# Kernel tuning notes

Measured on AMD Instinct MI355X. Metric: run time of the kernel, lower is better.

The kernel has to match this reference:

```python
"""Hybrid streaming-encoder trunk: DEPTH sandwich-normed layers, each a single mixer sub-layer built from three parallel branches on the same RMS-normed input.
Branches: (A) chunked gMLP spatial gating, (B) Griffin RG-LRU after a causal depthwise conv, (C) cross-attention into memory tokens.
Each branch is SiLU-gated, projected to D_MODEL, merged by per-channel sigmoid gates, then passed through one output projection.
Inputs: x (BATCH, SEQ, D_MODEL) float32, mem (BATCH, MEM_LEN, D_MODEL) float32, per-layer parameters stacked on a leading DEPTH axis.
Output: (BATCH, SEQ, D_MODEL).
"""
import jax, jax.numpy as jnp
from jax import lax

D_MODEL = 1024
BATCH = 8
SEQ = 4096
DEPTH = 4

CHUNK = 64
GMLP_BLOCK = 128
GMLP_GROUPS = 8
GMLP_WIDTH = D_MODEL
GMLP_GROUP_DIM = GMLP_WIDTH // GMLP_GROUPS
LRU_WIDTH = D_MODEL
LRU_HEADS = 8
LRU_HEAD_DIM = LRU_WIDTH // LRU_HEADS
LRU_C = 8.0
CONV_WIDTH = 4
MEM_LEN = 256
MEM_HEADS = 4
MEM_HEAD_DIM = D_MODEL // MEM_HEADS
MEM_WIDTH = MEM_HEADS * MEM_HEAD_DIM
N_BRANCH = 3
EPS = 1e-6
IN_SPLITS = (GMLP_WIDTH, GMLP_WIDTH, GMLP_WIDTH, LRU_WIDTH, LRU_WIDTH, MEM_WIDTH, MEM_WIDTH, N_BRANCH * D_MODEL)
IN_WIDTH = sum(IN_SPLITS)


def _rmsnorm(x, g):
    xf = x.astype(jnp.float32)
    y = xf * lax.rsqrt(jnp.mean(xf * xf, axis=-1, keepdims=True) + EPS)
    return (y * g.astype(jnp.float32)).astype(x.dtype)


def _layernorm(x, g, b):
    xf = x.astype(jnp.float32)
    mu = jnp.mean(xf, axis=-1, keepdims=True)
    var = jnp.mean(jnp.square(xf - mu), axis=-1, keepdims=True)
    y = (xf - mu) * lax.rsqrt(var + EPS)
    return (y * g.astype(jnp.float32) + b.astype(jnp.float32)).astype(x.dtype)


def _split_columns(z):
    idx, acc = [], 0
    for w in IN_SPLITS[:-1]:
        acc += w
        idx.append(acc)
    return jnp.split(z, idx, axis=-1)


def _gmlp_spatial(u, v, ln_g, ln_b, ws, bs):
    b, s, _ = u.shape
    n = s // GMLP_BLOCK
    vn = _layernorm(v, ln_g, ln_b).reshape(b, n, GMLP_BLOCK, GMLP_GROUPS, GMLP_GROUP_DIM)
    chunk_id = jnp.arange(GMLP_BLOCK) // CHUNK
    mask = chunk_id[:, None] >= chunk_id[None, :]
    w = jnp.where(mask[None], ws, jnp.zeros_like(ws))
    sv = jnp.einsum('gij,bnjgc->bnigc', w, vn) + jnp.transpose(bs)[None, None, :, :, None]
    return u * sv.reshape(b, s, GMLP_WIDTH)


def _rg_lru(xb, conv_w, conv_b, wr, br, wi, bi, lam):
    b, s, _ = xb.shape
    xp = jnp.pad(xb, ((0, 0), (CONV_WIDTH - 1, 0), (0, 0)))
    xc = conv_b + sum(xp[:, k:k + s] * conv_w[k] for k in range(CONV_WIDTH))
    xh = xc.reshape(b, s, LRU_HEADS, LRU_HEAD_DIM)
    r = jax.nn.sigmoid(jnp.einsum('bshc,hcd->bshd', xh, wr).reshape(b, s, LRU_WIDTH) + br)
    i = jax.nn.sigmoid(jnp.einsum('bshc,hcd->bshd', xh, wi).reshape(b, s, LRU_WIDTH) + bi)
    log_a = -LRU_C * r.astype(jnp.float32) * jax.nn.softplus(-lam.astype(jnp.float32))
    a = jnp.exp(log_a)
    mult = jnp.sqrt(-jnp.expm1(2.0 * log_a))
    u = mult * (i * xc).astype(jnp.float32)

    def combine(left, right):
        a1, h1 = left
        a2, h2 = right
        return a1 * a2, a2 * h1 + h2

    _, h = lax.associative_scan(combine, (a, u), axis=1)
    return h.astype(xb.dtype)


def _mem_attention(q, k, v):
    b, s, _ = q.shape
    qh = q.reshape(b, s, MEM_HEADS, MEM_HEAD_DIM)
    kh = k.reshape(b, MEM_LEN, MEM_HEADS, MEM_HEAD_DIM)
    vh = v.reshape(b, MEM_LEN, MEM_HEADS, MEM_HEAD_DIM)
    scores = jnp.einsum('bshd,bmhd->bhsm', qh, kh).astype(jnp.float32) * (MEM_HEAD_DIM ** -0.5)
    p = jax.nn.softmax(scores, axis=-1).astype(v.dtype)
    return jnp.einsum('bhsm,bmhd->bshd', p, vh).reshape(b, s, MEM_WIDTH)


def setup_inputs(seed: int = 0) -> dict:
    key = jax.random.key(seed)
    ks = jax.random.split(key, 32)

    def nrm(k, shape, scale):
        return jax.random.normal(k, shape, jnp.float32) * scale

    L = DEPTH
    u_a = jax.random.uniform(ks[20], (L, LRU_WIDTH), jnp.float32, 0.9, 0.999)
    a_base = u_a ** (1.0 / LRU_C)
    lru_lambda = jnp.log(a_base) - jnp.log1p(-a_base)
    return {
        'x': nrm(ks[0], (BATCH, SEQ, D_MODEL), 1.0),
        'mem': nrm(ks[1], (BATCH, MEM_LEN, D_MODEL), 1.0),
        'mem_norm_g': 1.0 + nrm(ks[2], (D_MODEL,), 0.05),
        'pre_norm_g': 1.0 + nrm(ks[3], (L, D_MODEL), 0.05),
        'post_norm_g': 1.0 + nrm(ks[4], (L, D_MODEL), 0.05),
        'w_in': nrm(ks[5], (L, D_MODEL, IN_WIDTH), D_MODEL ** -0.5),
        'gmlp_ln_g': 1.0 + nrm(ks[6], (L, GMLP_WIDTH), 0.05),
        'gmlp_ln_b': nrm(ks[7], (L, GMLP_WIDTH), 0.02),
        'gmlp_ws': nrm(ks[8], (L, GMLP_GROUPS, GMLP_BLOCK, GMLP_BLOCK), GMLP_BLOCK ** -0.5),
        'gmlp_bs': 1.0 + nrm(ks[9], (L, GMLP_GROUPS, GMLP_BLOCK), 0.05),
        'conv_w': nrm(ks[10], (L, CONV_WIDTH, LRU_WIDTH), CONV_WIDTH ** -0.5),
        'conv_b': nrm(ks[11], (L, LRU_WIDTH), 0.02),
        'lru_wr': nrm(ks[12], (L, LRU_HEADS, LRU_HEAD_DIM, LRU_HEAD_DIM), LRU_HEAD_DIM ** -0.5),
        'lru_br': nrm(ks[13], (L, LRU_WIDTH), 0.02),
        'lru_wi': nrm(ks[14], (L, LRU_HEADS, LRU_HEAD_DIM, LRU_HEAD_DIM), LRU_HEAD_DIM ** -0.5),
        'lru_bi': nrm(ks[15], (L, LRU_WIDTH), 0.02),
        'lru_lambda': lru_lambda,
        'w_kv': nrm(ks[16], (L, D_MODEL, 2 * MEM_WIDTH), D_MODEL ** -0.5),
        'w_pa': nrm(ks[17], (L, GMLP_WIDTH, D_MODEL), GMLP_WIDTH ** -0.5),
        'w_pb': nrm(ks[18], (L, LRU_WIDTH, D_MODEL), LRU_WIDTH ** -0.5),
        'w_pc': nrm(ks[19], (L, MEM_WIDTH, D_MODEL), MEM_WIDTH ** -0.5),
        'w_out': nrm(ks[21], (L, D_MODEL, D_MODEL), D_MODEL ** -0.5),
    }


def reference(x, mem, mem_norm_g, pre_norm_g, post_norm_g, w_in, gmlp_ln_g, gmlp_ln_b, gmlp_ws, gmlp_bs,
              conv_w, conv_b, lru_wr, lru_br, lru_wi, lru_bi, lru_lambda, w_kv, w_pa, w_pb, w_pc, w_out):
    b, s, _ = x.shape
    mem_n = _rmsnorm(mem, mem_norm_g)
    for l in range(DEPTH):
        h = _rmsnorm(x, pre_norm_g[l])
        z = h @ w_in[l]
        u, v, g_a, xb, g_b, q, g_c, merge_logits = _split_columns(z)
        y_a = _gmlp_spatial(u, v, gmlp_ln_g[l], gmlp_ln_b[l], gmlp_ws[l], gmlp_bs[l]) * jax.nn.silu(g_a)
        y_b = _rg_lru(xb, conv_w[l], conv_b[l], lru_wr[l], lru_br[l], lru_wi[l], lru_bi[l], lru_lambda[l]) * jax.nn.silu(g_b)
        k_m, v_m = jnp.split(mem_n @ w_kv[l], 2, axis=-1)
        y_c = _mem_attention(q, k_m, v_m) * jax.nn.silu(g_c)
        gates = jax.nn.sigmoid(merge_logits).reshape(b, s, N_BRANCH, D_MODEL)
        merged = (gates[:, :, 0] * (y_a @ w_pa[l])
                  + gates[:, :, 1] * (y_b @ w_pb[l])
                  + gates[:, :, 2] * (y_c @ w_pc[l]))
        x = x + _rmsnorm(merged @ w_out[l], post_norm_g[l])
    return x
```

## Files before the change

### kernel.hip

```cpp
#include <hip/hip_runtime.h>
#include <hip/hip_cooperative_groups.h>
#include <cstdio>
#include <cstdint>
namespace cg = cooperative_groups;

#ifndef MK_MULTI
#define MK_MULTI 0
#endif

#ifndef DBL
#define DBL 0
#endif
#ifndef DRYM
#define DRYM 0
#endif
#ifndef PH_MASK
#define PH_MASK 0x3FF
#endif
#define LAS __attribute__((address_space(3)))
typedef unsigned short bf16_t;
typedef short bf16x8 __attribute__((ext_vector_type(8)));
typedef short s16x4 __attribute__((ext_vector_type(4)));
typedef float f32x4 __attribute__((ext_vector_type(4)));
typedef float f32x2 __attribute__((ext_vector_type(2)));
// ... 87 lines not shown
#define PG8_STAGE(bufoff, gbase, voff) do { _Pragma("unroll") for (int _i = 0; _i < 2; ++_i) \
        __builtin_amdgcn_global_load_lds((const unsigned*)((const char*)(gbase) + (voff)[_i]), (LAS unsigned*)(lds + (bufoff) + ldsw + _i * 8192), 16, 0, 0); } while (0)
#define PG8_LDA(dst, b, h) do { _Pragma("unroll") for (int m = 0; m < 4; ++m) _Pragma("unroll") for (int k = 0; k < 2; ++k) dst[m][k] = *(const LAS bf16x8*)(lds + PG8_SA(b, h) + aoff + m * 2048 + k * 1024); } while (0)
#define PG8_LDB(dst, b, h) do { _Pragma("unroll") for (int n = 0; n < 2; ++n) _Pragma("unroll") for (int k = 0; k < 2; ++k) dst[n][k] = *(const LAS bf16x8*)(lds + PG8_SB(b, h) + boff + n * 2048 + k * 1024); } while (0)
#define PG8_MMA(ai, bj, At, Bt) do { __builtin_amdgcn_s_setprio(1); _Pragma("unroll") for (int m = 0; m < 4; ++m) _Pragma("unroll") for (int n = 0; n < 2; ++n) _Pragma("unroll") for (int k = 0; k < 2; ++k) \
        acc[ai][bj][m][n] = __builtin_amdgcn_mfma_f32_16x16x32_bf16(Bt[n][k], At[m][k], acc[ai][bj][m][n], 0, 0, 0); __builtin_amdgcn_s_setprio(0); } while (0)
#define PG8_WAIT_V(n) asm volatile("s_waitcnt vmcnt(" #n ")" ::: "memory")
#define PG8_WAIT_L(n) asm volatile("s_waitcnt lgkmcnt(" #n ")" ::: "memory")
#define PG8_BAR __builtin_amdgcn_s_barrier()
#define PG8_SCHED __builtin_amdgcn_sched_barrier(0)
    Unit cur, nxt; int ui = 0;
    if (!S.next(0, cur)) return;
    f32x4 acc[2][2][4][2];
#pragma unroll
    for (int a = 0; a < 2; ++a)
#pragma unroll
        for (int b = 0; b < 2; ++b)
#pragma unroll
            for (int m = 0; m < 4; ++m)
#pragma unroll
                for (int n = 0; n < 2; ++n) acc[a][b][m][n] = (f32x4){0.f, 0.f, 0.f, 0.f};
    bf16x8 At[4][2], B0[2][2], B1[2][2];
    const char* cA = cur.A; const char* cB = cur.B;
    PG8_STAGE(PG8_SB(0, 0), cB, voffB); PG8_STAGE(PG8_SB(0, 1), cB + hstepB, voffB); PG8_STAGE(PG8_SA(0, 0), cA, voffA); PG8_STAGE(PG8_SA(0, 1), cA + hstep, voffA);
    if (wr == 1) PG8_BAR;
    PG8_WAIT_V(2); PG8_BAR;
    PG8_STAGE(PG8_SB(1, 0), cB + kstep, voffB); PG8_STAGE(PG8_SA(1, 0), cA + kstep, voffA); PG8_STAGE(PG8_SB(1, 1), cB + hstepB + kstep, voffB);
    PG8_WAIT_V(6); PG8_BAR;
    for (;;) {
        const bool has_next = S.next(ui + 1, nxt);
        const char* nA = has_next ? nxt.A : cA; const char* nB = has_next ? nxt.B : cB;
        for (int t = 0; t < nt; t += 2) {
            const bool last = (t == nt - 2);
            const char* a1 = cA + (size_t)(t + 1) * kstep;
            const char* a2 = last ? nA : cA + (size_t)(t + 2) * kstep; const char* b2 = last ? nB : cB + (size_t)(t + 2) * kstep;
            const char* a3 = a2 + kstep; const char* b3 = b2 + kstep;
            PG8_LDB(B0, 0, 0); PG8_LDB(B1, 0, 1); PG8_SCHED; PG8_LDA(At, 0, 0); PG8_STAGE(PG8_SA(1, 1), a1 + hstep, voffA);
            PG8_WAIT_V(8); PG8_WAIT_L(0); PG8_BAR; PG8_MMA(0, 0, At, B0); PG8_MMA(0, 1, At, B1); PG8_BAR; PG8_SCHED;
            PG8_LDA(At, 0, 1); PG8_STAGE(PG8_SB(0, 0), b2, voffB); PG8_STAGE(PG8_SB(0, 1), b2 + hstepB, voffB); PG8_STAGE(PG8_SA(0, 0), a2, voffA);
            PG8_WAIT_V(8); PG8_WAIT_L(0); PG8_BAR; PG8_MMA(1, 0, At, B0); PG8_MMA(1, 1, At, B1); PG8_BAR; PG8_SCHED;
            PG8_LDB(B0, 1, 0); PG8_LDB(B1, 1, 1); PG8_SCHED; PG8_LDA(At, 1, 0); PG8_STAGE(PG8_SA(0, 1), a2 + hstep, voffA);
            PG8_WAIT_V(8); PG8_WAIT_L(0); PG8_BAR; PG8_MMA(0, 0, At, B0); PG8_MMA(0, 1, At, B1); PG8_BAR; PG8_SCHED;
            PG8_LDA(At, 1, 1); PG8_STAGE(PG8_SB(1, 0), b3, voffB); PG8_STAGE(PG8_SB(1, 1), b3 + hstepB, voffB); PG8_STAGE(PG8_SA(1, 0), a3, voffA);
            PG8_WAIT_V(8); PG8_WAIT_L(0); PG8_BAR; PG8_MMA(1, 0, At, B0); PG8_MMA(1, 1, At, B1); PG8_BAR; PG8_SCHED;
        }
        if constexpr (ALIGN_EPI) { if (wr == 0) PG8_BAR; }
        bool zero = true;
        if constexpr (!Epi::AFTER_DRAIN) zero = E(acc, cur, wr, wc, fr, fq);
        if (!has_next) break;
        if (zero) {
#pragma unroll
            for (int a = 0; a < 2; ++a)
#pragma unroll
                for (int b = 0; b < 2; ++b)
#pragma unroll
                    for (int m = 0; m < 4; ++m)
#pragma unroll
                        for (int n = 0; n < 2; ++n) acc[a][b][m][n] = (f32x4){0.f, 0.f, 0.f, 0.f};
        }
        cur = nxt; cA = nA; cB = nB; ++ui;
        if constexpr (ALIGN_EPI) { if (wr == 1) PG8_BAR; }
    }
    PG8_WAIT_V(0);
    if constexpr (!ALIGN_EPI) { if (wr == 0) PG8_BAR; }
    PG8_BAR;
    if constexpr (Epi::AFTER_DRAIN) E.fused(acc, cur, wr, wc, fr, fq, lds, wid, lane);
#undef PG8_SA
#undef PG8_SB
#undef PG8_STAGE
#undef PG8_LDA
#undef PG8_LDB
#undef PG8_MMA
#undef PG8_WAIT_V
#undef PG8_WAIT_L
#undef PG8_BAR
#undef PG8_SCHED
}

struct EpiBf16 {
    static constexpr bool PERM = true, AFTER_DRAIN = false;
    bf16_t* O; int ldc; size_t split_stride; int split; const float* rowss; float* lnp;
    __device__ __forceinline__ bool operator()(f32x4 (&acc)[2][2][4][2], const Unit& u, int wr, int wc, int fr, int fq) const {
        const int row0 = u.r0 + wr * 64 + fr, pn = u.c0 >> 8;
        const bool paired = pn < 8, vtile = (pn >> 2) == 2, gtile = (pn >> 2) == 4 || (pn >> 2) == 6;
        const int slot = paired ? 0 : (pn < 12 ? 1 : (pn >> 2));
        bf16_t* base = O + (size_t)slot * split_stride;
        const int col0 = paired ? (pn * 128 + wc * 32 + 8 * fq) : ((pn & 3) * 256 + wc * 64 + 8 * fq);
#pragma unroll
        for (int ai = 0; ai < 2; ++ai)
#pragma unroll
            for (int m = 0; m < 4; ++m) { bf16_t* rowp = base + (size_t)(row0 + ai * HALF + m * 16) * ldc + col0;
                float rs = 1.0f; if (rowss) { const f32x4 q = *(const f32x4*)(rowss + (size_t)(row0 + ai * HALF + m * 16) * 4); rs = __builtin_amdgcn_rsqf((((q.x + q.y) + q.z) + q.w) * (1.0f / D) + EPS); }
                if (paired) {
                    const f32x4 u0 = acc[ai][0][m][0] * rs, u1 = acc[ai][0][m][1] * rs, g0 = acc[ai][1][m][0] * rs, g1 = acc[ai][1][m][1] * rs;
                    u32x4 w; w.x = cvt_pk_bf16(u0[0] * silu(g0[0]), u0[1] * silu(g0[1])); w.y = cvt_pk_bf16(u0[2] * silu(g0[2]), u0[3] * silu(g0[3]));
                    w.z = cvt_pk_bf16(u1[0] * silu(g1[0]), u1[1] * silu(g1[1])); w.w = cvt_pk_bf16(u1[2] * silu(g1[2]), u1[3] * silu(g1[3]));
                    *(u32x4*)rowp = w;
                } else {
                    float ls = 0.f, lq = 0.f;
#pragma unroll
                    for (int bj = 0; bj < 2; ++bj) { f32x4 v0 = acc[ai][bj][m][0] * rs, v1 = acc[ai][bj][m][1] * rs;
                        if (gtile) { v0 = (f32x4){silu(v0[0]), silu(v0[1]), silu(v0[2]), silu(v0[3])}; v1 = (f32x4){silu(v1[0]), silu(v1[1]), silu(v1[2]), silu(v1[3])}; }
                        if (vtile) { ls += ((v0[0] + v0[1]) + (v0[2] + v0[3])) + ((v1[0] + v1[1]) + (v1[2] + v1[3]));
                            lq += ((v0[0] * v0[0] + v0[1] * v0[1]) + (v0[2] * v0[2] + v0[3] * v0[3])) + ((v1[0] * v1[0] + v1[1] * v1[1]) + (v1[2] * v1[2] + v1[3] * v1[3])); }
                        u32x4 w; w.x = cvt_pk_bf16(v0[0], v0[1]); w.y = cvt_pk_bf16(v0[2], v0[3]); w.z = cvt_pk_bf16(v1[0], v1[1]); w.w = cvt_pk_bf16(v1[2], v1[3]);
                        *(u32x4*)(rowp + bj * 32) = w; }
                    if (vtile) {
                        ls += __shfl_xor(ls, 16); ls += __shfl_xor(ls, 32); lq += __shfl_xor(lq, 16); lq += __shfl_xor(lq, 32);
                        if (fq == 0) *(f32x2*)(lnp + ((size_t)(row0 + ai * HALF + m * 16) * 16 + (pn & 3) * 4 + wc) * 2) = (f32x2){ls, lq}; } } }
        return true;
    }
};
struct EpiKV {
    static constexpr bool PERM = true, AFTER_DRAIN = false;
    bf16_t* KM; bf16_t* VT;
    __device__ __forceinline__ bool operator()(f32x4 (&acc)[2][2][4][2], const Unit& u, int wr, int wc, int fr, int fq) const {
        const int l = u.aux >> 1, isv = u.aux & 1; const int ldc = isv ? MROWS : D;
        bf16_t* base = (isv ? VT : KM) + (size_t)l * MROWS * D;
        const int row0 = u.r0 + wr * 64 + fr, col0 = u.c0 + wc * 64 + 8 * fq;
#pragma unroll
        for (int ai = 0; ai < 2; ++ai)
#pragma unroll
            for (int m = 0; m < 4; ++m) { bf16_t* rowp = base + (size_t)(row0 + ai * HALF + m * 16) * ldc + col0;
#pragma unroll
                for (int bj = 0; bj < 2; ++bj) { const f32x4 v0 = acc[ai][bj][m][0], v1 = acc[ai][bj][m][1];
                    u32x4 w; w.x = cvt_pk_bf16(v0[0], v0[1]); w.y = cvt_pk_bf16(v0[2], v0[3]); w.z = cvt_pk_bf16(v1[0], v1[1]); w.w = cvt_pk_bf16(v1[2], v1[3]);
                    *(u32x4*)(rowp + bj * 32) = w; } }
        return true;
    }
};
struct EpiF32 {
    static constexpr bool PERM = false, AFTER_DRAIN = false;
    float* C;
    __device__ __forceinline__ bool operator()(f32x4 (&acc)[2][2][4][2], const Unit& u, int wr, int wc, int fr, int fq) const {
        const int row0 = u.r0 + wr * 64 + fr, col0 = u.c0 + wc * 32 + 4 * fq;
#pragma unroll
        for (int ai = 0; ai < 2; ++ai)
#pragma unroll
            for (int m = 0; m < 4; ++m) { float* rowp = C + (size_t)(row0 + ai * HALF + m * 16) * D + col0;
#pragma unroll
                for (int bj = 0; bj < 2; ++bj)
#pragma unroll
                    for (int n = 0; n < 2; ++n) *(f32x4*)(rowp + bj * HALF + n * 16) = acc[ai][bj][m][n]; }
        return true;
    }
};

struct EpiOutNorm {
    static constexpr bool PERM = false, AFTER_DRAIN = true;
    const float* xsrc; float* xdst; bf16_t* H; const float* gpost; const float* gpre; float* slot1; float* slot2; unsigned* cnt; unsigned want;
    __device__ __forceinline__ bool operator()(f32x4 (&acc)[2][2][4][2], const Unit& u, int wr, int wc, int fr, int fq) const { return true; }
    __device__ __forceinline__ void fused(f32x4 (&acc)[2][2][4][2], const Unit& u, int wr, int wc, int fr, int fq, LAS unsigned char* lds, int wid, int lane) const {
        const int row0 = u.r0 + wr * 64 + fr, col0 = u.c0 + wc * 32 + 4 * fq, pn = u.c0 >> 8, tid = wid * 64 + lane;
        LAS float* P = (LAS float*)lds;
#pragma unroll
        for (int ai = 0; ai < 2; ++ai)
#pragma unroll
            for (int m = 0; m < 4; ++m) { float sq = 0.f;
#pragma unroll
                for (int bj = 0; bj < 2; ++bj)
#pragma unroll
                    for (int n = 0; n < 2; ++n) { const f32x4 v = acc[ai][bj][m][n]; sq += (v[0] * v[0] + v[1] * v[1]) + (v[2] * v[2] + v[3] * v[3]); }
                sq += __shfl_xor(sq, 16); sq += __shfl_xor(sq, 32);
                if (fq == 0) P[(ai * HALF + wr * 64 + m * 16 + fr) * 4 + wc] = sq; }
        asm volatile("s_waitcnt lgkmcnt(0)" ::: "memory"); __builtin_amdgcn_s_barrier(); asm volatile("" ::: "memory");
        if (tid < 256) { const f32x4 q = *(const LAS f32x4*)(P + tid * 4); __hip_atomic_store(slot1 + (size_t)(u.r0 + tid) * 4 + pn, ((q.x + q.y) + q.z) + q.w, __ATOMIC_RELAXED, __HIP_MEMORY_SCOPE_AGENT); }
        asm volatile("s_waitcnt vmcnt(0) lgkmcnt(0)" ::: "memory"); __builtin_amdgcn_s_barrier(); asm volatile("" ::: "memory");
        unsigned* pc = cnt + 64 * (u.r0 >> 8);
        if (wid == 0) {
            if (lane == 0) __hip_atomic_fetch_add(pc, 1u, __ATOMIC_RELAXED, __HIP_MEMORY_SCOPE_AGENT);
            unsigned sp = 0;
            while ((unsigned)__builtin_amdgcn_readfirstlane(__hip_atomic_load(pc, __ATOMIC_RELAXED, __HIP_MEMORY_SCOPE_AGENT)) < want) { __builtin_amdgcn_s_sleep(1); if (++sp > (1u << 22)) break; }
            __builtin_amdgcn_fence(__ATOMIC_ACQUIRE, "agent");
            asm volatile("s_waitcnt vmcnt(0)" ::: "memory"); }
        asm volatile("" ::: "memory"); __builtin_amdgcn_s_barrier(); asm volatile("" ::: "memory");
        f32x4 gp[2][2], gq[2][2];
#pragma unroll
        for (int bj = 0; bj < 2; ++bj)
#pragma unroll
            for (int n = 0; n < 2; ++n) { gp[bj][n] = *(const f32x4*)(gpost + col0 + bj * HALF + n * 16); gq[bj][n] = H ? *(const f32x4*)(gpre + col0 + bj * HALF + n * 16) : (f32x4){0.f, 0.f, 0.f, 0.f}; }
#pragma unroll
        for (int ai = 0; ai < 2; ++ai)
#pragma unroll
            for (int m = 0; m < 4; ++m) { const int row = row0 + ai * HALF + m * 16; const size_t off = (size_t)row * D + col0;
                const float t0 = __hip_atomic_load(slot1 + (size_t)row * 4 + 0, __ATOMIC_RELAXED, __HIP_MEMORY_SCOPE_AGENT), t1 = __hip_atomic_load(slot1 + (size_t)row * 4 + 1, __ATOMIC_RELAXED, __HIP_MEMORY_SCOPE_AGENT),
// ... 212 lines not shown
        for (int i = 0; i < 16; ++i) { ar[i] = 0.f; ai[i] = 0.f; }
#pragma unroll
        for (int s = 0; s < 8; ++s) { const bf16x8 a = *(const LAS bf16x8*)(lds + LR_XA + (tb * 32 + l31) * 272 + (16 * s + 8 * hh) * 2);
            ar = __builtin_amdgcn_mfma_f32_32x32x16_bf16(a, wr_f[s], ar, 0, 0, 0); ai = __builtin_amdgcn_mfma_f32_32x32x16_bf16(a, wi_f[s], ai, 0, 0, 0); }
#pragma unroll
        for (int i = 0; i < 16; ++i) { const int t = tb * 32 + crow(i, hh);
            const float r = sigm(ar[i] + br), ig = sigm(ai[i] + bi);
            const float la = -c8 * r; const float a0 = fexp(la);
            const float dr = bflo(cvt_pk_bf16(one_minus_exp(la, a0, wser), 0.f));
            const float a = 1.0f - dr; const float mult = __builtin_amdgcn_sqrtf(fmaxf(dr * (2.0f - dr), 0.f));
            const float xcv = UU[t * 128 + dl];
            const unsigned pk = cvt_pk_bf16(dr, mult * ig * xcv);
            UA[t * 128 + dl] = a; UU[t * 128 + dl] = bfhi(pk);
            if (PASS == 1) *(unsigned*)((char*)lau + ((size_t)(row0 + tb * 32 + (i & 3) + 8 * (i >> 2)) * D * 4) + lauoff) = pk; }
        __syncthreads();
        { const int d = tid & 127, seg = tid >> 7; float A = 1.f, H = 0.f;
#pragma unroll
          for (int t = 0; t < 16; ++t) { const float a = UA[(seg * 16 + t) * 128 + d], uu = UU[(seg * 16 + t) * 128 + d]; H = a * H + uu; A *= a; }
          SEG[(seg * 128 + d) * 2] = A; SEG[(seg * 128 + d) * 2 + 1] = H;
          __syncthreads();
          const int cb = tile & 1; float cA = CAR[(cb * 128 + d) * 2], cH = CAR[(cb * 128 + d) * 2 + 1];
          for (int s2 = 0; s2 < seg; ++s2) { const float a2 = SEG[(s2 * 128 + d) * 2], h2 = SEG[(s2 * 128 + d) * 2 + 1]; cH = a2 * cH + h2; cA *= a2; }
          if (PASS == 2) { float h = cH;
#pragma unroll
              for (int t = 0; t < 16; ++t) { const float a = UA[(seg * 16 + t) * 128 + d], uu = UU[(seg * 16 + t) * 128 + d]; h = a * h + uu;
                  const float g = bf1(gv[t]); go[(size_t)t * D] = f2bf(h * silu(g)); } }
          if (seg == 3) { CAR[((cb ^ 1) * 128 + d) * 2] = cA * A; CAR[((cb ^ 1) * 128 + d) * 2 + 1] = A * cH + H; }
        }
    }
    __syncthreads();
    if (PASS == 1) {
        if (tid < 128) { __hip_atomic_store(agg + ((size_t)item * 128 + tid) * 2, CAR[tid * 2], __ATOMIC_RELAXED, __HIP_MEMORY_SCOPE_AGENT); __hip_atomic_store(agg + ((size_t)item * 128 + tid) * 2 + 1, CAR[tid * 2 + 1], __ATOMIC_RELAXED, __HIP_MEMORY_SCOPE_AGENT); }
        asm volatile("s_waitcnt vmcnt(0)" ::: "memory");
        __syncthreads();
        if (tid == 0) __hip_atomic_store((unsigned*)(ws + WS_LFLAG) + 16 * item, pass_tag, __ATOMIC_RELAXED, __HIP_MEMORY_SCOPE_AGENT);
    }
    __syncthreads();
}
constexpr int L2_SA = 0, L2_SH = 16384, L2_CIN = 32768;
__device__ __forceinline__ void lru_pass2(KP p, LAS unsigned char* lds, int l, int item, unsigned pass_tag, bool dry = false) {
    const int tid = otid(), dg = tid & 15, seg = tid >> 4;
    const int e8 = item & 7, head = (item >> 3) & 7, bl = item >> 6;
    unsigned char* ws = ows(p->ws);
    bf16_t* zgb = (bf16_t*)(ws + WS_Z + 4 * ZSLOT); bf16_t* zgo = dry ? (bf16_t*)(ws + WS_H) : zgb; const unsigned* lau = (const unsigned*)(ws + WS_LAU); float* agg = (float*)(ws + WS_AGG);
    const int rowbase = bl * SEQ + e8 * 512;
    LAS float* SA = (LAS float*)(lds + L2_SA); LAS float* SH = (LAS float*)(lds + L2_SH); LAS float* CIN = (LAS float*)(lds + L2_CIN);
    if (tid < 64) {
        if (tid < e8) { unsigned sp = 0; while (__hip_atomic_load((unsigned*)(ws + WS_LFLAG) + 16 * (item - e8 + tid), __ATOMIC_RELAXED, __HIP_MEMORY_SCOPE_AGENT) != pass_tag) { __builtin_amdgcn_s_sleep(1); if (++sp > (1u << 22)) break; } }
        __builtin_amdgcn_fence(__ATOMIC_ACQUIRE, "agent");
        asm volatile("s_waitcnt vmcnt(0)" ::: "memory"); }
    __syncthreads();
    float carry = 0.f;
    if (tid < 128) { for (int e = 0; e < e8; ++e) { const float a2 = __hip_atomic_load(agg + ((size_t)(item - e8 + e) * 128 + tid) * 2, __ATOMIC_RELAXED, __HIP_MEMORY_SCOPE_AGENT), h2 = __hip_atomic_load(agg + ((size_t)(item - e8 + e) * 128 + tid) * 2 + 1, __ATOMIC_RELAXED, __HIP_MEMORY_SCOPE_AGENT); carry = a2 * carry + h2; } }
    u32x4 pk[4][2], pkn[4][2], gv[4], gn[4];
    { const size_t o = (size_t)(rowbase + seg * 4) * D + head * 128 + dg * 8;
#pragma unroll
      for (int t = 0; t < 4; ++t) { pkn[t][0] = *(const u32x4*)(lau + o + (size_t)t * D); pkn[t][1] = *(const u32x4*)(lau + o + (size_t)t * D + 4); gn[t] = *(const u32x4*)(zgb + o + (size_t)t * D); } }
    for (int tile = 0; tile < 4; ++tile) {
        const size_t o = (size_t)(rowbase + tile * 128 + seg * 4) * D + head * 128 + dg * 8;
#pragma unroll
        for (int t = 0; t < 4; ++t) { pk[t][0] = pkn[t][0]; pk[t][1] = pkn[t][1]; gv[t] = gn[t]; }
        if (tile + 1 < 4) {
#pragma unroll
            for (int t = 0; t < 4; ++t) { pkn[t][0] = *(const u32x4*)(lau + o + (size_t)(128 + t) * D); pkn[t][1] = *(const u32x4*)(lau + o + (size_t)(128 + t) * D + 4); gn[t] = *(const u32x4*)(zgb + o + (size_t)(128 + t) * D); } }
        float A[8], H[8];
#pragma unroll
        for (int e = 0; e < 8; ++e) { A[e] = 1.f; H[e] = 0.f; }
#pragma unroll
        for (int t = 0; t < 4; ++t)
#pragma unroll
            for (int e = 0; e < 8; ++e) { const unsigned w = pk[t][e >> 2][e & 3]; const float a = 1.0f - bflo(w); H[e] = a * H[e] + bfhi(w); A[e] *= a; }
        *(LAS f32x4*)(SA + seg * 128 + dg * 8) = (f32x4){A[0], A[1], A[2], A[3]}; *(LAS f32x4*)(SA + seg * 128 + dg * 8 + 4) = (f32x4){A[4], A[5], A[6], A[7]};
        *(LAS f32x4*)(SH + seg * 128 + dg * 8) = (f32x4){H[0], H[1], H[2], H[3]}; *(LAS f32x4*)(SH + seg * 128 + dg * 8 + 4) = (f32x4){H[4], H[5], H[6], H[7]};
        __syncthreads();
        if (tid < 128) {
#pragma unroll 8
            for (int s2 = 0; s2 < 32; ++s2) { CIN[s2 * 128 + tid] = carry; carry = SA[s2 * 128 + tid] * carry + SH[s2 * 128 + tid]; } }
        __syncthreads();
        const f32x4 c0 = *(const LAS f32x4*)(CIN + seg * 128 + dg * 8), c1 = *(const LAS f32x4*)(CIN + seg * 128 + dg * 8 + 4);
        float h[8] = {c0[0], c0[1], c0[2], c0[3], c1[0], c1[1], c1[2], c1[3]};
#pragma unroll
        for (int t = 0; t < 4; ++t) { float y[8]; const u32x4 g = gv[t]; const float g8[8] = {bflo(g.x), bfhi(g.x), bflo(g.y), bfhi(g.y), bflo(g.z), bfhi(g.z), bflo(g.w), bfhi(g.w)};
#pragma unroll
            for (int e = 0; e < 8; ++e) { const unsigned w = pk[t][e >> 2][e & 3]; h[e] = (1.0f - bflo(w)) * h[e] + bfhi(w); y[e] = h[e] * g8[e]; }
            u32x4 w4; w4.x = cvt_pk_bf16(y[0], y[1]); w4.y = cvt_pk_bf16(y[2], y[3]); w4.z = cvt_pk_bf16(y[4], y[5]); w4.w = cvt_pk_bf16(y[6], y[7]);
            *(u32x4*)(zgo + o + (size_t)t * D) = w4; }
    }
    __syncthreads();
}
__device__ __forceinline__ void ln_stats(KP p) {
    const int tid = otid(), lane = tid & 63, wave = tid >> 6;
    unsigned char* ws = ows(p->ws);
    const bf16_t* zv = (const bf16_t*)(ws + WS_Z + 1 * ZSLOT); float* st = (float*)(ws + WS_STATS);
    const int bid = obid();
    for (int k = 0; k < 8; ++k) { const int row = bid * 64 + wave * 8 + k; if (row >= TC) break;
        const u32x4* r = (const u32x4*)(zv + (size_t)row * D) + lane; const u32x4 a = r[0], b = r[64];
        float x[16] = {bflo(a.x), bfhi(a.x), bflo(a.y), bfhi(a.y), bflo(a.z), bfhi(a.z), bflo(a.w), bfhi(a.w), bflo(b.x), bfhi(b.x), bflo(b.y), bfhi(b.y), bflo(b.z), bfhi(b.z), bflo(b.w), bfhi(b.w)};
        float s = 0.f;
#pragma unroll
        for (int i = 0; i < 16; ++i) s += x[i];
        const float mean = wave_sum(s) * (1.0f / D); float q = 0.f;
#pragma unroll
        for (int i = 0; i < 16; ++i) { const float d = x[i] - mean; q += d * d; }
        const float rstd = __builtin_amdgcn_rsqf(wave_sum(q) * (1.0f / D) + EPS);
        if (lane == 0) { st[row * 2] = mean; st[row * 2 + 1] = rstd; } }
}

constexpr int GM_LN = 36864;
constexpr int GM_SV = 40960;
__device__ __forceinline__ void gmlp_items(KP p, LAS unsigned char* lds, int l, int c, int G, bool dry = false) {
    const int tid = otid(), lane = tid & 63, wave = tid >> 6, l31 = lane & 31, hh = lane >> 5;
    unsigned char* ws = ows(p->ws);
    const int nitems = (TC / 128) * 8;
    if (c >= nitems) return;
    const int g = c & 7;
    bf16_t* zu = (bf16_t*)(ws + WS_Z); bf16_t* zuo = dry ? (bf16_t*)(ws + WS_H) : zu; const bf16_t* zv = (const bf16_t*)(ws + WS_Z + 1 * ZSLOT); const bf16_t* zga = (const bf16_t*)(ws + WS_Z + 2 * ZSLOT);
    const float* lnp = (const float*)(ws + WS_LNP);
    LAS float* LN = (LAS float*)(lds + GM_LN); LAS float* SV = (LAS float*)(lds + GM_SV);
    if (tid < 256) LN[tid] = (tid < 128) ? asglobal(p->in[I_LNG])[l * D + g * 128 + tid] : asglobal(p->in[I_LNB])[l * D + g * 128 + tid - 128];
    const int cb = wave & 3, ib0 = (wave >> 2) * 2;
    bf16x8 wf[2][8];
    { const bf16_t* wg = (const bf16_t*)(ws + WS_WG) + (size_t)(l * 8 + g) * 128 * 128;
#pragma unroll
      for (int q = 0; q < 2; ++q)
#pragma unroll
        for (int s = 0; s < 8; ++s) wf[q][s] = *(const bf16x8*)(wg + (size_t)((ib0 + q) * 32 + l31) * 128 + 16 * s + 8 * hh); }
    const int c8 = tid & 15, jt = tid >> 4;
    const float* bsp = asglobal(p->in[I_BS]) + (size_t)(l * 8 + g) * 128;
    u32x4 vq[4]; f32x2 pq[4];
    { const int row0 = (c >> 3) * 128;
#pragma unroll
      for (int k = 0; k < 4; ++k) { vq[k] = *(const u32x4*)(zv + (size_t)(row0 + jt + 32 * k) * D + g * 128 + c8 * 8); pq[k] = *(const f32x2*)(lnp + (size_t)(row0 + jt + 32 * k) * 32 + 2 * c8); } }
    __syncthreads();
    for (int item = c; item < nitems; item += G) {
        const int row0 = (item >> 3) * 128;
#pragma unroll
        for (int k = 0; k < 4; ++k) { const int j = jt + 32 * k; float ssum = pq[k].x, qsum = pq[k].y;
#pragma unroll
            for (int o = 1; o < 16; o <<= 1) { ssum += __shfl_xor(ssum, o); qsum += __shfl_xor(qsum, o); }
            const float mean = ssum * (1.0f / D), rstd = __builtin_amdgcn_rsqf(fmaxf(qsum * (1.0f / D) - mean * mean, 0.f) + EPS);
            const u32x4 v = vq[k];
            const float x[8] = {bflo(v.x), bfhi(v.x), bflo(v.y), bfhi(v.y), bflo(v.z), bfhi(v.z), bflo(v.w), bfhi(v.w)};
            const int colb = ((((j >> 3) ^ c8) & 15) * 8 + (j & 7)) * 2;
#pragma unroll
            for (int e = 0; e < 8; ++e) { const float y = (x[e] - mean) * rstd * LN[c8 * 8 + e] + LN[128 + c8 * 8 + e]; *(LAS bf16_t*)(lds + (c8 * 8 + e) * 272 + colb) = f2bf(y); } }
        __syncthreads();
        if (item + G < nitems) { const int rown = ((item + G) >> 3) * 128;
#pragma unroll
            for (int k = 0; k < 4; ++k) { vq[k] = *(const u32x4*)(zv + (size_t)(rown + jt + 32 * k) * D + g * 128 + c8 * 8); pq[k] = *(const f32x2*)(lnp + (size_t)(rown + jt + 32 * k) * 32 + 2 * c8); } }
        u32x4 uq[4]; float bq[4];
#pragma unroll
        for (int k = 0; k < 4; ++k) { const size_t off = (size_t)(row0 + jt + 32 * k) * D + g * 128 + c8 * 8; uq[k] = *(const u32x4*)(zu + off); bq[k] = bsp[jt + 32 * k]; }
        f32x16 acc[2];
#pragma unroll
        for (int q = 0; q < 2; ++q)
#pragma unroll
            for (int i = 0; i < 16; ++i) acc[q][i] = 0.f;
#pragma unroll
        for (int s = 0; s < 8; ++s) { const int ch = cb * 32 + l31; const bf16x8 a = *(const LAS bf16x8*)(lds + ch * 272 + ((((2 * s + hh) ^ (ch >> 3)) & 15) * 16));
#pragma unroll
            for (int q = 0; q < 2; ++q) acc[q] = __builtin_amdgcn_mfma_f32_32x32x16_bf16(a, wf[q][s], acc[q], 0, 0, 0); }
#pragma unroll
        for (int q = 0; q < 2; ++q)
#pragma unroll
            for (int rg = 0; rg < 4; ++rg) *(LAS f32x4*)(SV + ((ib0 + q) * 32 + l31) * 132 + cb * 32 + 8 * rg + 4 * hh) = (f32x4){acc[q][4 * rg], acc[q][4 * rg + 1], acc[q][4 * rg + 2], acc[q][4 * rg + 3]};
        __syncthreads();
#pragma unroll
// ... 4 lines not shown
            const float u8[8] = {bflo(uu.x), bfhi(uu.x), bflo(uu.y), bfhi(uu.y), bflo(uu.z), bfhi(uu.z), bflo(uu.w), bfhi(uu.w)};
            float y[8];
#pragma unroll
            for (int e = 0; e < 8; ++e) y[e] = u8[e] * (sv[e] + bq[k]);
            u32x4 w; w.x = cvt_pk_bf16(y[0], y[1]); w.y = cvt_pk_bf16(y[2], y[3]); w.z = cvt_pk_bf16(y[4], y[5]); w.w = cvt_pk_bf16(y[6], y[7]);
            *(u32x4*)(zuo + off) = w; }
    }
    __syncthreads();
}

constexpr int AT_STRIDE = 528;
__device__ __forceinline__ void attn_item(KP p, LAS unsigned char* lds, int l, int chunk, int item, bool dry = false) {
    const int tid = otid(), lane = tid & 63, wave = tid >> 6, l31 = lane & 31, hh = lane >> 5;
    const int tile = item & 15, hd = (item >> 4) & 3, bl = item >> 6, bg = chunk * BPC + bl;
    unsigned char* ws = ows(p->ws);
    const bf16_t* zq = (const bf16_t*)(ws + WS_Z + 5 * ZSLOT); bf16_t* zgc = (bf16_t*)(ws + WS_Z + 6 * ZSLOT); bf16_t* zgco = dry ? (bf16_t*)(ws + WS_H) : zgc;
    const bf16_t* KM = (const bf16_t*)(ws + WS_KM) + (size_t)l * MROWS * D + (size_t)bg * MEML * D + hd * 256;
    const bf16_t* VT = (const bf16_t*)(ws + WS_VT) + (size_t)l * D * MROWS + (size_t)hd * 256 * MROWS + bg * MEML;
    const int trow = bl * SEQ + tile * 256 + wave * 32 + l31;
    const bf16_t* qp = zq + (size_t)trow * D + hd * 256 + 8 * hh;
    const unsigned koff = (unsigned)((tid >> 5) * D + (tid & 31) * 8) * 2u, voff = (unsigned)((tid >> 5) * MROWS + (tid & 31) * 8) * 2u;
    const unsigned loff = (unsigned)((tid >> 5) * AT_STRIDE + (tid & 31) * 16);
#pragma unroll
    for (int k = 0; k < 16; ++k) *(LAS u32x4*)(lds + loff + k * 16 * AT_STRIDE) = *(const u32x4*)((const char*)KM + (size_t)k * 16 * D * 2 + koff);
    __syncthreads();
    const float k2 = 0.0625f * 1.44269504089f;
    bf16x8 pf[8][2];
    u32x4 vpre[8];
    float mA = 0.f, sumA = 0.f, alphaA = 1.f, sum = 0.f;
#pragma unroll
    for (int half = 0; half < 2; ++half) {
        f32x16 sc[4];
#pragma unroll
        for (int mb = 0; mb < 4; ++mb)
#pragma unroll
            for (int i = 0; i < 16; ++i) sc[mb][i] = 0.f;
        bf16x8 qc[4], qn[4];
#pragma unroll
        for (int s4 = 0; s4 < 4; ++s4) qc[s4] = *(const bf16x8*)(qp + 16 * s4);
#pragma unroll 1
        for (int sg = 0; sg < 4; ++sg) {
            if (sg < 3) {
#pragma unroll
                for (int s4 = 0; s4 < 4; ++s4) qn[s4] = *(const bf16x8*)(qp + 64 * (sg + 1) + 16 * s4); }
#pragma unroll
            for (int s4 = 0; s4 < 4; ++s4)
#pragma unroll
                for (int mb = 0; mb < 4; ++mb) { const bf16x8 a = *(const LAS bf16x8*)(lds + (half * 128 + mb * 32 + l31) * AT_STRIDE + (64 * sg + 16 * s4 + 8 * hh) * 2);
                    sc[mb] = __builtin_amdgcn_mfma_f32_32x32x16_bf16(a, qc[s4], sc[mb], 0, 0, 0); }
#pragma unroll
            for (int s4 = 0; s4 < 4; ++s4) qc[s4] = qn[s4];
        }
        if (half == 1) {
            __builtin_amdgcn_sched_barrier(0);
#pragma unroll
            for (int k = 0; k < 8; ++k) vpre[k] = *(const u32x4*)((const char*)VT + (size_t)k * 16 * MROWS * 2 + voff); }
        float mh = -3.0e38f;
#pragma unroll
        for (int mb = 0; mb < 4; ++mb)
#pragma unroll
            for (int i = 0; i < 16; ++i) mh = fmaxf(mh, sc[mb][i]);
        mh = fmaxf(mh, __shfl_xor(mh, 32));
        float mref;
        if (half == 0) { mA = mh; mref = mh; } else { mref = fmaxf(mA, mh); alphaA = __builtin_amdgcn_exp2f((mA - mref) * k2); }
        float sh = 0.f;
#pragma unroll
        for (int mb = 0; mb < 4; ++mb) {
#pragma unroll
            for (int i = 0; i < 16; ++i) { const float e = __builtin_amdgcn_exp2f((sc[mb][i] - mref) * k2); sc[mb][i] = e; sh += e; }
#pragma unroll
            for (int s2 = 0; s2 < 2; ++s2) { u32x4 w;
                w.x = cvt_pk_bf16(sc[mb][8 * s2 + 0], sc[mb][8 * s2 + 1]); w.y = cvt_pk_bf16(sc[mb][8 * s2 + 2], sc[mb][8 * s2 + 3]);
                w.z = cvt_pk_bf16(sc[mb][8 * s2 + 4], sc[mb][8 * s2 + 5]); w.w = cvt_pk_bf16(sc[mb][8 * s2 + 6], sc[mb][8 * s2 + 7]);
                pf[half * 4 + mb][s2] = __builtin_bit_cast(bf16x8, w); } }
        sh += __shfl_xor(sh, 32);
        if (half == 0) sumA = sh; else sum = sumA * alphaA + sh;
    }
    const float inv = frcp(sum);
    __syncthreads();
#pragma unroll
    for (int k = 0; k < 8; ++k) *(LAS u32x4*)(lds + loff + k * 16 * AT_STRIDE) = vpre[k];
#pragma unroll
    for (int k = 8; k < 16; ++k) *(LAS u32x4*)(lds + loff + k * 16 * AT_STRIDE) = *(const u32x4*)((const char*)VT + (size_t)k * 16 * MROWS * 2 + voff);
    u32x2 gcr[4][4];
    { const size_t off0 = (size_t)trow * D + hd * 256 + 4 * hh;
#pragma unroll
      for (int b4 = 0; b4 < 4; ++b4)
#pragma unroll
        for (int rg = 0; rg < 4; ++rg) gcr[b4][rg] = *(const u32x2*)(zgc + off0 + b4 * 32 + 8 * rg); }
    __syncthreads();
#pragma unroll
    for (int db = 0; db < 8; ++db) { f32x16 o; u32x2 gc[4];
#pragma unroll
        for (int rg = 0; rg < 4; ++rg) gc[rg] = gcr[db & 3][rg];
        if (db < 4) { const size_t off1 = (size_t)trow * D + hd * 256 + (db + 4) * 32 + 4 * hh;
#pragma unroll
            for (int rg = 0; rg < 4; ++rg) gcr[db & 3][rg] = *(const u32x2*)(zgc + off1 + 8 * rg); }
#pragma unroll
        for (int i = 0; i < 16; ++i) o[i] = 0.f;
#pragma unroll
        for (int mb = 0; mb < 8; ++mb) {
            if (mb == 4) {
#pragma unroll
                for (int i = 0; i < 16; ++i) o[i] *= alphaA; }
#pragma unroll
            for (int s2 = 0; s2 < 2; ++s2) { const LAS unsigned char* vp = lds + (db * 32 + l31) * AT_STRIDE + (mb * 32 + 16 * s2 + 4 * hh) * 2;
                const s16x4 lo = *(const LAS s16x4*)vp, hi = *(const LAS s16x4*)(vp + 16);
                const bf16x8 a = __builtin_shufflevector(lo, hi, 0, 1, 2, 3, 4, 5, 6, 7);
                o = __builtin_amdgcn_mfma_f32_32x32x16_bf16(a, pf[mb][s2], o, 0, 0, 0); } }
#pragma unroll
        for (int rg = 0; rg < 4; ++rg) { const size_t off = (size_t)trow * D + hd * 256 + db * 32 + 8 * rg + 4 * hh;
            const float g4[4] = {bflo(gc[rg].x), bfhi(gc[rg].x), bflo(gc[rg].y), bfhi(gc[rg].y)};
            float y[4];
#pragma unroll
            for (int j = 0; j < 4; ++j) y[j] = o[4 * rg + j] * inv * g4[j];
            u32x2 w; w.x = cvt_pk_bf16(y[0], y[1]); w.y = cvt_pk_bf16(y[2], y[3]); *(u32x2*)(zgco + off) = w; } }
    __syncthreads();
}

__device__ __forceinline__ void row_phase(KP p, int l, int chunk, bool dry = false) {
    const int tid = otid(), lane = tid & 63, wave = tid >> 6;
    const int gw = obid() * 8 + wave, NGW = ogrid() * 8;
    unsigned char* ws = ows(p->ws);
    const float* outf = (const float*)(ws + WS_Z);
    const float* xsrc = (l == 0) ? asglobal(p->in[I_X]) : asglobal(p->out);
    const float* gpost = asglobal(p->in[I_POSTG]) + l * D; const float* gpre = asglobal(p->in[I_PREG]) + (l + 1 < DEPTH ? l + 1 : 0) * D;
    bf16_t* H = dry ? (bf16_t*)(ws + WS_Z + 4 * ZSLOT) : (bf16_t*)(ws + WS_H);
    float* xout = dry ? (float*)(ws + WS_Z + 2 * ZSLOT) - (size_t)chunk * TC * D : asglobal(p->out);
    for (int r = gw; r < TC; r += NGW) {
        const size_t grow = (size_t)chunk * TC + r;
        const f32x4* orow = (const f32x4*)(outf + (size_t)r * D) + lane; const f32x4* xr = (const f32x4*)(xsrc + grow * D) + lane;
        f32x4 o[4], x[4]; float s = 0.f;
#pragma unroll
        for (int j = 0; j < 4; ++j) { o[j] = orow[64 * j]; x[j] = xr[64 * j]; s += (o[j].x * o[j].x + o[j].y * o[j].y) + (o[j].z * o[j].z + o[j].w * o[j].w); }
        const float r1 = __builtin_amdgcn_rsqf(wave_sum(s) * (1.0f / D) + EPS); float s2 = 0.f;
        f32x4* xo = (f32x4*)(xout + grow * D) + lane;
#pragma unroll
        for (int j = 0; j < 4; ++j) { const f32x4 gv = ((const f32x4*)gpost)[lane + 64 * j]; x[j] = x[j] + o[j] * r1 * gv; xo[64 * j] = x[j];
            s2 += (x[j].x * x[j].x + x[j].y * x[j].y) + (x[j].z * x[j].z + x[j].w * x[j].w); }
        if (l + 1 < DEPTH) {
            const float r2 = __builtin_amdgcn_rsqf(wave_sum(s2) * (1.0f / D) + EPS); u32x2* h8 = (u32x2*)(H + (size_t)r * D) + lane;
#pragma unroll
            for (int j = 0; j < 4; ++j) { const f32x4 gv = ((const f32x4*)gpre)[lane + 64 * j]; u32x2 w; w.x = cvt_pk_bf16(x[j].x * r2 * gv.x, x[j].y * r2 * gv.y); w.y = cvt_pk_bf16(x[j].z * r2 * gv.z, x[j].w * r2 * gv.w); h8[64 * j] = w; }
        } else if (chunk + 1 < NCH) {
            rms_row_to_bf16(asglobal(p->in[I_X]) + ((size_t)(chunk + 1) * TC + r) * D, asglobal(p->in[I_PREG]), H + (size_t)r * D, lane);
        }
    }
}

#define XB_TMO      128
#define XB_XCNT(j)  (256  + 64 * (j))
#define XB_XSUB(j)  (1280 + 64 * (j))
#define XB_XGEN(j)  (2304 + 64 * (j))
#define XB_TOP      3328
#define XB_TOPGEN   3392
#define XCD_BAR_WORDS 3456
#define XB_SPIN_CAP (1u << 22)
__device__ __forceinline__ unsigned xb_ld(unsigned* p)              { return __hip_atomic_load(p, __ATOMIC_RELAXED, __HIP_MEMORY_SCOPE_AGENT); }
__device__ __forceinline__ unsigned xb_add(unsigned* p, unsigned v) { return __hip_atomic_fetch_add(p, v, __ATOMIC_RELAXED, __HIP_MEMORY_SCOPE_AGENT); }
__device__ __forceinline__ unsigned xb_xcc_id() { return (unsigned)__builtin_amdgcn_s_getreg((3 << 11) | 20) & 0xFu; }
#define XB_SPIN(cond, bar) do { unsigned _sp = 0; while (cond) { __builtin_amdgcn_s_sleep(1); \
    if ((++_sp & 255u) == 0u) { if (xb_ld(&(bar)[XB_TMO])) break; if (_sp > XB_SPIN_CAP) { atomicAdd(&(bar)[XB_TMO], 1u); break; } } } } while (0)
struct XcdBarrier { unsigned* bar; unsigned x; volatile LAS unsigned* st; };
__device__ __forceinline__ XcdBarrier xcd_barrier_post(unsigned* bar, volatile LAS unsigned* st) {
    XcdBarrier b; b.bar = bar; b.x = xb_xcc_id(); b.st = st;
    if (threadIdx.x == 0) (void)xb_add(&bar[XB_XCNT(b.x)], 1u);
    return b;
}
__device__ __forceinline__ void xcd_barrier_complete(unsigned* bar, unsigned x, unsigned& nloc, unsigned& nx) {
    const unsigned G = gridDim.x * gridDim.y * gridDim.z;
    unsigned sum, cnt, mine, sp = 0u;
    for (;;) {
        sum = 0u; cnt = 0u; mine = 0u;
#pragma unroll
        for (unsigned j = 0; j < 16; ++j) { const unsigned c = xb_ld(&bar[XB_XCNT(j)]); sum += c; cnt += (c > 0u) ? 1u : 0u; mine = (j == x) ? c : mine; }
        if (sum == G) break;
        __builtin_amdgcn_s_sleep(1);
        if ((++sp & 255u) == 0u) { if (xb_ld(&bar[XB_TMO])) break; if (sp > XB_SPIN_CAP) { atomicAdd(&bar[XB_TMO], 1u); break; } }
    }
    nloc = mine > 0u ? mine : 1u; nx = cnt > 0u ? cnt : 1u;
}
__device__ __forceinline__ void xcd_barrier(const XcdBarrier& b) {
    asm volatile("s_waitcnt vmcnt(0)" ::: "memory");
    __syncthreads();
    if (threadIdx.x == 0) {
        unsigned* bar = (unsigned*)ows((unsigned char*)b.bar);
        __builtin_amdgcn_s_waitcnt(0);
        unsigned nloc = b.st[0], nx = b.st[1];
        if (nloc == 0u) { xcd_barrier_complete(bar, b.x, nloc, nx); b.st[0] = nloc; b.st[1] = nx; }
        const unsigned old = xb_add(&bar[XB_XSUB(b.x)], 1u);
        const unsigned gen = old / nloc;
        if (old + 1u == (gen + 1u) * nloc) {
            __builtin_amdgcn_fence(__ATOMIC_RELEASE, "agent");
            asm volatile("s_waitcnt vmcnt(0)" ::: "memory");
            const unsigned og = xb_add(&bar[XB_TOP], 1u);
            const unsigned tg = og / nx;
            if (og + 1u == (tg + 1u) * nx) xb_add(&bar[XB_TOPGEN], 1u);
            else XB_SPIN(xb_ld(&bar[XB_TOPGEN]) == tg, bar);
            __builtin_amdgcn_fence(__ATOMIC_ACQUIRE, "agent");
// ... 97 lines not shown
```

Before: 5.743 ms.

## Defer gate SiLU to consumers and widen attention epilogue stores via permlane swap

The SiLU on the LRU and memory-attention gate columns now runs where those gates are consumed (the LRU scan and the attention epilogue) instead of in the input-projection GEMM epilogue. The gates are stored raw as bf16. The attention epilogue now uses permlane32_swap to regroup the MFMA output so each lane owns 8 contiguous columns, which turns the 8-byte gate loads and output stores into 16-byte ones. This trims epilogue work in the big GEMM and widens memory accesses. In exchange it recomputes SiLU in two consumer kernels and adds cross-lane swaps, and it changes rounding slightly because SiLU is now applied after bf16 rounding of the gate.

```diff
diff --git a/kernel.hip b/kernel.hip
--- a/kernel.hip
+++ b/kernel.hip
@@ -193,7 +193,7 @@
     bf16_t* O; int ldc; size_t split_stride; int split; const float* rowss; float* lnp;
     __device__ __forceinline__ bool operator()(f32x4 (&acc)[2][2][4][2], const Unit& u, int wr, int wc, int fr, int fq) const {
         const int row0 = u.r0 + wr * 64 + fr, pn = u.c0 >> 8;
-        const bool paired = pn < 8, vtile = (pn >> 2) == 2, gtile = (pn >> 2) == 4 || (pn >> 2) == 6;
+        const bool paired = pn < 8, vtile = (pn >> 2) == 2;
         const int slot = paired ? 0 : (pn < 12 ? 1 : (pn >> 2));
         bf16_t* base = O + (size_t)slot * split_stride;
         const int col0 = paired ? (pn * 128 + wc * 32 + 8 * fq) : ((pn & 3) * 256 + wc * 64 + 8 * fq);
@@ -210,8 +210,7 @@
                 } else {
                     float ls = 0.f, lq = 0.f;
 #pragma unroll
-                    for (int bj = 0; bj < 2; ++bj) { f32x4 v0 = acc[ai][bj][m][0] * rs, v1 = acc[ai][bj][m][1] * rs;
-                        if (gtile) { v0 = (f32x4){silu(v0[0]), silu(v0[1]), silu(v0[2]), silu(v0[3])}; v1 = (f32x4){silu(v1[0]), silu(v1[1]), silu(v1[2]), silu(v1[3])}; }
+                    for (int bj = 0; bj < 2; ++bj) { const f32x4 v0 = acc[ai][bj][m][0] * rs, v1 = acc[ai][bj][m][1] * rs;
                         if (vtile) { ls += ((v0[0] + v0[1]) + (v0[2] + v0[3])) + ((v1[0] + v1[1]) + (v1[2] + v1[3]));
                             lq += ((v0[0] * v0[0] + v0[1] * v0[1]) + (v0[2] * v0[2] + v0[3] * v0[3])) + ((v1[0] * v1[0] + v1[1] * v1[1]) + (v1[2] * v1[2] + v1[3] * v1[3])); }
                         u32x4 w; w.x = cvt_pk_bf16(v0[0], v0[1]); w.y = cvt_pk_bf16(v0[2], v0[3]); w.z = cvt_pk_bf16(v1[0], v1[1]); w.w = cvt_pk_bf16(v1[2], v1[3]);
@@ -590,7 +589,7 @@
 #pragma unroll
         for (int t = 0; t < 4; ++t) { float y[8]; const u32x4 g = gv[t]; const float g8[8] = {bflo(g.x), bfhi(g.x), bflo(g.y), bfhi(g.y), bflo(g.z), bfhi(g.z), bflo(g.w), bfhi(g.w)};
 #pragma unroll
-            for (int e = 0; e < 8; ++e) { const unsigned w = pk[t][e >> 2][e & 3]; h[e] = (1.0f - bflo(w)) * h[e] + bfhi(w); y[e] = h[e] * g8[e]; }
+            for (int e = 0; e < 8; ++e) { const unsigned w = pk[t][e >> 2][e & 3]; h[e] = (1.0f - bflo(w)) * h[e] + bfhi(w); y[e] = h[e] * silu(g8[e]); }
             u32x4 w4; w4.x = cvt_pk_bf16(y[0], y[1]); w4.y = cvt_pk_bf16(y[2], y[3]); w4.z = cvt_pk_bf16(y[4], y[5]); w4.w = cvt_pk_bf16(y[6], y[7]);
             *(u32x4*)(zgo + o + (size_t)t * D) = w4; }
     }
@@ -761,20 +760,20 @@
     for (int k = 0; k < 8; ++k) *(LAS u32x4*)(lds + loff + k * 16 * AT_STRIDE) = vpre[k];
 #pragma unroll
     for (int k = 8; k < 16; ++k) *(LAS u32x4*)(lds + loff + k * 16 * AT_STRIDE) = *(const u32x4*)((const char*)VT + (size_t)k * 16 * MROWS * 2 + voff);
-    u32x2 gcr[4][4];
-    { const size_t off0 = (size_t)trow * D + hd * 256 + 4 * hh;
+    u32x4 gcr[4][2];
+    { const size_t off0 = (size_t)trow * D + hd * 256 + 8 * hh;
 #pragma unroll
       for (int b4 = 0; b4 < 4; ++b4)
 #pragma unroll
-        for (int rg = 0; rg < 4; ++rg) gcr[b4][rg] = *(const u32x2*)(zgc + off0 + b4 * 32 + 8 * rg); }
-    __syncthreads();
-#pragma unroll
-    for (int db = 0; db < 8; ++db) { f32x16 o; u32x2 gc[4];
-#pragma unroll
-        for (int rg = 0; rg < 4; ++rg) gc[rg] = gcr[db & 3][rg];
-        if (db < 4) { const size_t off1 = (size_t)trow * D + hd * 256 + (db + 4) * 32 + 4 * hh;
-#pragma unroll
-            for (int rg = 0; rg < 4; ++rg) gcr[db & 3][rg] = *(const u32x2*)(zgc + off1 + 8 * rg); }
+        for (int k = 0; k < 2; ++k) gcr[b4][k] = *(const u32x4*)(zgc + off0 + b4 * 32 + 16 * k); }
+    __syncthreads();
+#pragma unroll
+    for (int db = 0; db < 8; ++db) { f32x16 o; u32x4 gc[2];
+#pragma unroll
+        for (int k = 0; k < 2; ++k) gc[k] = gcr[db & 3][k];
+        if (db < 4) { const size_t off1 = (size_t)trow * D + hd * 256 + (db + 4) * 32 + 8 * hh;
+#pragma unroll
+            for (int k = 0; k < 2; ++k) gcr[db & 3][k] = *(const u32x4*)(zgc + off1 + 16 * k); }
 #pragma unroll
         for (int i = 0; i < 16; ++i) o[i] = 0.f;
 #pragma unroll
@@ -788,12 +787,17 @@
                 const bf16x8 a = __builtin_shufflevector(lo, hi, 0, 1, 2, 3, 4, 5, 6, 7);
                 o = __builtin_amdgcn_mfma_f32_32x32x16_bf16(a, pf[mb][s2], o, 0, 0, 0); } }
 #pragma unroll
-        for (int rg = 0; rg < 4; ++rg) { const size_t off = (size_t)trow * D + hd * 256 + db * 32 + 8 * rg + 4 * hh;
-            const float g4[4] = {bflo(gc[rg].x), bfhi(gc[rg].x), bflo(gc[rg].y), bfhi(gc[rg].y)};
-            float y[4];
-#pragma unroll
-            for (int j = 0; j < 4; ++j) y[j] = o[4 * rg + j] * inv * g4[j];
-            u32x2 w; w.x = cvt_pk_bf16(y[0], y[1]); w.y = cvt_pk_bf16(y[2], y[3]); *(u32x2*)(zgco + off) = w; } }
+        for (int k = 0; k < 2; ++k) { float v8[8];
+#pragma unroll
+            for (int j = 0; j < 4; ++j) { typedef unsigned u2v __attribute__((ext_vector_type(2)));
+                const u2v sw = __builtin_amdgcn_permlane32_swap(__float_as_uint(o[8 * k + j]), __float_as_uint(o[8 * k + 4 + j]), false, false);
+                v8[j] = __uint_as_float(sw[0]); v8[4 + j] = __uint_as_float(sw[1]); }
+            const u32x4 g = gc[k]; const float g8[8] = {bflo(g.x), bfhi(g.x), bflo(g.y), bfhi(g.y), bflo(g.z), bfhi(g.z), bflo(g.w), bfhi(g.w)};
+            float y[8];
+#pragma unroll
+            for (int e = 0; e < 8; ++e) y[e] = v8[e] * inv * silu(g8[e]);
+            u32x4 w; w.x = cvt_pk_bf16(y[0], y[1]); w.y = cvt_pk_bf16(y[2], y[3]); w.z = cvt_pk_bf16(y[4], y[5]); w.w = cvt_pk_bf16(y[6], y[7]);
+            *(u32x4*)(zgco + (size_t)trow * D + hd * 256 + db * 32 + 16 * k + 8 * hh) = w; } }
     __syncthreads();
 }
 
```

Result: no change. 5.682 ms (-1.1%).
